# Performance work log

Hardware: AMD Instinct MI355X
Metric: run time of the kernel (lower is better)

## Reference

```python
import math
import jax
import jax.numpy as jnp
from jax import lax
import numpy as np

D_MODEL = 2048
BATCH = 4
SEQ = 2048
DEPTH = 2

CTX_LEN = 256
GRID_W = 64
EPS = 1e-6
N_BRANCH = 3

POOL_WINDOWS = (2, 4, 8, 16)
POOL_WIDTH = D_MODEL // 2
POOL_GROUP = POOL_WIDTH // len(POOL_WINDOWS)

DIFF_HEADS = 8
DIFF_HEAD_DIM = 64
DIFF_VDIM = 2 * DIFF_HEAD_DIM
DIFF_WIDTH = DIFF_HEADS * DIFF_VDIM
ROPE_THETA = 10000.0
Q_BLOCK = 128

GLA_HEADS = 4
GLA_DV = D_MODEL // 2 // GLA_HEADS
GLA_DK = GLA_DV // 2
GLA_KW = GLA_HEADS * GLA_DK
GLA_VW = GLA_HEADS * GLA_DV
GLA_RANK = 16
GLA_NORMALIZER = 16.0
GLA_CHUNK = 64

IN_SIZES = (POOL_WIDTH, POOL_WIDTH,
            DIFF_WIDTH, DIFF_WIDTH, DIFF_WIDTH, DIFF_WIDTH,
            GLA_KW, GLA_KW, GLA_VW, GLA_VW,
            GLA_RANK, GLA_RANK,
            N_BRANCH * D_MODEL)
D_IN = sum(IN_SIZES)


def split_in(z):
    idx = np.cumsum(IN_SIZES)[:-1].tolist()
    return jnp.split(z, idx, axis=-1)


def rms_norm(x, gain):
    xf = x.astype(jnp.float32)
    y = xf * lax.rsqrt(jnp.mean(xf * xf, axis=-1, keepdims=True) + EPS)
    return (y * gain.astype(jnp.float32)).astype(x.dtype)


def axial_rope(rows, cols):
    n_freq = DIFF_HEAD_DIM // 4
    inv = ROPE_THETA ** (-jnp.arange(n_freq, dtype=jnp.float32) / n_freq)
    ang = jnp.concatenate([rows.astype(jnp.float32)[:, None] * inv,
                           cols.astype(jnp.float32)[:, None] * inv], axis=-1)
    return jnp.cos(ang), jnp.sin(ang)


def apply_rope(t, cos, sin):
    half = DIFF_HEAD_DIM // 2
    tf = t.astype(jnp.float32)
    t1, t2 = tf[..., :half], tf[..., half:]
    cs = cos[None, :, None, None, :]
    sn = sin[None, :, None, None, :]
    return jnp.concatenate([t1 * cs - t2 * sn, t2 * cs + t1 * sn], axis=-1).astype(t.dtype)


def pool_mix(u, w_grp, scale):
    B, L, _ = u.shape
    uf = u.astype(jnp.float32)
    cs = jnp.concatenate([jnp.zeros_like(uf[:, :1]), jnp.cumsum(uf, axis=1)], axis=1)
    t = jnp.arange(L)
    groups = []
    for gi, w in enumerate(POOL_WINDOWS):
        sl = slice(gi * POOL_GROUP, (gi + 1) * POOL_GROUP)
        hi = jnp.clip(t + w // 2, 0, L)
        lo = jnp.clip(t - w // 2, 0, L)
        cnt = (hi - lo).astype(jnp.float32)[None, :, None]
        mean = (cs[:, hi, sl] - cs[:, lo, sl]) / cnt
        groups.append(mean - uf[:, :, sl])
    d = jnp.stack(groups, axis=2)
    y = jnp.einsum('blgc,gcd->blgd', d, w_grp.astype(jnp.float32)).reshape(B, L, POOL_WIDTH)
    return (y * scale.astype(jnp.float32)).astype(u.dtype)


def diff_attend(q, k, v, lam):
    s = jnp.einsum('bqhjd,bkhjd->bhjqk', q, k).astype(jnp.float32) * DIFF_HEAD_DIM ** -0.5
    p = jax.nn.softmax(s, axis=-1)
    a = p[:, :, 0] - lam * p[:, :, 1]
    return jnp.einsum('bhqk,bkhe->bqhe', a.astype(v.dtype), v)


def diff_post(o, subln, lambda_init):
    B, L = o.shape[:2]
    return (rms_norm(o, subln) * (1.0 - lambda_init)).reshape(B, L, DIFF_WIDTH)


def gla_log_decay(lr, w2, b):
    return jax.nn.log_sigmoid((lr @ w2 + b).astype(jnp.float32)) / GLA_NORMALIZER


def gla_chunk_scan(q, k, v, g, s0):
    B, L, H, _ = q.shape
    n = L // GLA_CHUNK
    C = GLA_CHUNK

    def chunks(t):
        return jnp.moveaxis(t.reshape(B, n, C, H, t.shape[-1]), 1, 0)

    lower = jnp.tril(jnp.ones((C, C), dtype=bool))[None, :, :, None, None]

    def step(s, inp):
        qc, kc, vc, gc = inp
        b = jnp.cumsum(gc, axis=1)
        o = jnp.einsum('bthk,bhkv->bthv', qc * jnp.exp(b), s)
        rel = jnp.exp(jnp.where(lower, b[:, :, None] - b[:, None], -jnp.inf))
        att = jnp.einsum('bthk,btshk,bshk->bhts', qc, rel, kc)
        o = o + jnp.einsum('bhts,bshv->bthv', att, vc)
        b_last = b[:, -1]
        s = s * jnp.exp(b_last)[..., None] + jnp.einsum(
            'bshk,bshv->bhkv', kc * jnp.exp(b_last[:, None] - b), vc)
        return s, o

    s, o = lax.scan(step, s0, (chunks(q), chunks(k), chunks(v), chunks(g)))
    return jnp.moveaxis(o, 0, 1).reshape(B, L, H, v.shape[-1]), s


def gla_final_state(k, v, g):
    b = jnp.cumsum(g, axis=1)
    return jnp.einsum('blhk,blhv->bhkv', k * jnp.exp(b[:, -1:] - b), v)


def gla_post(o, gain, gate):
    B, L = o.shape[:2]
    return rms_norm(o, gain).reshape(B, L, GLA_VW).astype(gate.dtype) * jax.nn.silu(gate)


def flip(t):
    return jnp.flip(t, axis=1)


def merge_branches(pool_o, diff_o, gla_o, mg, wbp, wbd, wbg, w_out):
    gp, gd, gg = jnp.split(jax.nn.sigmoid(mg), N_BRANCH, axis=-1)
    y = gp * (pool_o @ wbp) + gd * (diff_o @ wbd) + gg * (gla_o @ wbg)
    return y @ w_out


def hybrid_layer(x, ctx, c, c_ctx, cos, sin, norm_g, w_ada, b_ada, w_in, pool_w, pool_scale,
                 q_norm, k_norm, lam_q1, lam_k1, lam_q2, lam_k2, subln,
                 wgf, bgf, wgb, bgb, gla_norm, wbp, wbd, wbg, w_out,
                 lambda_init, need_ctx_out):
    B, L, _ = x.shape
    Lc = ctx.shape[1]
    shift, scale, gate = jnp.split(jax.nn.silu(c) @ w_ada + b_ada, 3, axis=-1)
    shift_c, scale_c, gate_c = jnp.split(jax.nn.silu(c_ctx) @ w_ada + b_ada, 3, axis=-1)
    h = rms_norm(x, norm_g) * (1.0 + scale[:, None]) + shift[:, None]
    hc = rms_norm(ctx, norm_g) * (1.0 + scale_c) + shift_c
    (pu, pg, dq, dk, dv, dg, gq, gk, gv, gg, glf, glb, mg) = split_in(h @ w_in)
    (pu_c, pg_c, dq_c, dk_c, dv_c, dg_c, gq_c, gk_c, gv_c, gg_c, glf_c, glb_c, mg_c) = split_in(hc @ w_in)

    pool_l = pool_mix(pu, pool_w, pool_scale) * jax.nn.silu(pg)

    def qk_heads(t, gain):
        return rms_norm(t.reshape(t.shape[0], t.shape[1], DIFF_HEADS, 2, DIFF_HEAD_DIM), gain)

    lam = (jnp.exp(jnp.sum(lam_q1.astype(jnp.float32) * lam_k1.astype(jnp.float32)))
           - jnp.exp(jnp.sum(lam_q2.astype(jnp.float32) * lam_k2.astype(jnp.float32)))
           + lambda_init)
    q_l = apply_rope(qk_heads(dq, q_norm), cos, sin)
    k_l = apply_rope(qk_heads(dk, k_norm), cos, sin)
    v_l = dv.reshape(B, L, DIFF_HEADS, DIFF_VDIM)
    k_c = qk_heads(dk_c, k_norm)
    v_c = dv_c.reshape(B, Lc, DIFF_HEADS, DIFF_VDIM)
    k_all = jnp.concatenate([k_c, k_l], axis=1)
    v_all = jnp.concatenate([v_c, v_l], axis=1)
    nb = L // Q_BLOCK
    qb = jnp.swapaxes(q_l.reshape(B, nb, Q_BLOCK, DIFF_HEADS, 2, DIFF_HEAD_DIM), 0, 1)
    o_l = lax.map(lambda qq: diff_attend(qq, k_all, v_all, lam), qb)
    o_l = jnp.swapaxes(o_l, 0, 1).reshape(B, L, DIFF_HEADS, DIFF_VDIM)
    diff_l = diff_post(o_l, subln, lambda_init) * jax.nn.silu(dg)

    def gla_inputs(tq, tk, tv, tlf, tlb):
        n = tq.shape[1]
        q_ = (tq.astype(jnp.float32) * GLA_DK ** -0.5).reshape(B, n, GLA_HEADS, GLA_DK)
        k_ = tk.astype(jnp.float32).reshape(B, n, GLA_HEADS, GLA_DK)
        v_ = tv.astype(jnp.float32).reshape(B, n, GLA_HEADS, GLA_DV)
        gf_ = gla_log_decay(tlf, wgf, bgf).reshape(B, n, GLA_HEADS, GLA_DK)
        gb_ = gla_log_decay(tlb, wgb, bgb).reshape(B, n, GLA_HEADS, GLA_DK)
        return q_, k_, v_, gf_, gb_

    ql, kl, vl, gfl, gbl = gla_inputs(gq, gk, gv, glf, glb)
    qc, kc, vc, gfc, gbc = gla_inputs(gq_c, gk_c, gv_c, glf_c, glb_c)
    s0 = jnp.zeros((B, GLA_HEADS, GLA_DK, GLA_DV), jnp.float32)
    if need_ctx_out:
        oc_f, s_f = gla_chunk_scan(qc, kc, vc, gfc, s0)
        oc_b, s_b = gla_chunk_scan(flip(qc), flip(kc), flip(vc), flip(gbc), s0)
        gla_c = gla_post(oc_f + flip(oc_b), gla_norm, gg_c)
    else:
        s_f = gla_final_state(kc, vc, gfc)
        s_b = gla_final_state(flip(kc), flip(vc), flip(gbc))
    ol_f, _ = gla_chunk_scan(ql, kl, vl, gfl, s_f)
    ol_b, _ = gla_chunk_scan(flip(ql), flip(kl), flip(vl), flip(gbl), s_b)
    gla_l = gla_post(ol_f + flip(ol_b), gla_norm, gg)

    x_new = x + gate[:, None] * merge_branches(pool_l, diff_l, gla_l, mg, wbp, wbd, wbg, w_out)
    if need_ctx_out:
        pool_c = pool_mix(pu_c, pool_w, pool_scale) * jax.nn.silu(pg_c)
        q_c = qk_heads(dq_c, q_norm)
        o_c = diff_attend(q_c, k_c, v_c, lam)
        diff_c = diff_post(o_c, subln, lambda_init) * jax.nn.silu(dg_c)
        ctx_new = ctx + gate_c * merge_branches(pool_c, diff_c, gla_c, mg_c, wbp, wbd, wbg, w_out)
    else:
        ctx_new = ctx
    return x_new, ctx_new


def setup_inputs(seed: int = 0) -> dict:
    key = jax.random.key(seed)
    ks = jax.random.split(key, 32)
    D = D_MODEL
    NL = DEPTH

    def nrm(k, shape, s):
        return jax.random.normal(k, shape, jnp.float32) * s

    return {
        "x": nrm(ks[0], (BATCH, SEQ, D), 1.0),
        "c": nrm(ks[1], (BATCH, D), 1.0),
        "ctx": nrm(ks[2], (BATCH, CTX_LEN, D), 1.0),
        "c_ctx": nrm(ks[3], (D,), 1.0),
        "norm_g": 1.0 + nrm(ks[4], (NL, D), 0.02),
        "w_ada": nrm(ks[5], (NL, D, 3 * D), 0.5 * D ** -0.5),
        "b_ada": nrm(ks[6], (NL, 3 * D), 0.01),
        "w_in": nrm(ks[7], (NL, D, D_IN), D ** -0.5),
        "pool_w": nrm(ks[8], (NL, len(POOL_WINDOWS), POOL_GROUP, POOL_GROUP), POOL_GROUP ** -0.5),
        "pool_scale": 1.0 + nrm(ks[9], (NL, POOL_WIDTH), 0.02),
        "diff_q_norm": 1.0 + nrm(ks[10], (NL, DIFF_HEAD_DIM), 0.02),
        "diff_k_norm": 1.0 + nrm(ks[11], (NL, DIFF_HEAD_DIM), 0.02),
        "diff_lam_q1": nrm(ks[12], (NL, DIFF_HEAD_DIM), 0.1),
        "diff_lam_k1": nrm(ks[13], (NL, DIFF_HEAD_DIM), 0.1),
        "diff_lam_q2": nrm(ks[14], (NL, DIFF_HEAD_DIM), 0.1),
        "diff_lam_k2": nrm(ks[15], (NL, DIFF_HEAD_DIM), 0.1),
        "diff_subln": 1.0 + nrm(ks[16], (NL, DIFF_VDIM), 0.02),
        "gla_w_gate_f": nrm(ks[17], (NL, GLA_RANK, GLA_KW), GLA_RANK ** -0.5),
        "gla_b_gate_f": nrm(ks[18], (NL, GLA_KW), 0.01),
        "gla_w_gate_b": nrm(ks[19], (NL, GLA_RANK, GLA_KW), GLA_RANK ** -0.5),
        "gla_b_gate_b": nrm(ks[20], (NL, GLA_KW), 0.01),
        "gla_norm": 1.0 + nrm(ks[21], (NL, GLA_DV), 0.02),
        "w_branch_pool": nrm(ks[22], (NL, POOL_WIDTH, D), POOL_WIDTH ** -0.5),
        "w_branch_diff": nrm(ks[23], (NL, DIFF_WIDTH, D), DIFF_WIDTH ** -0.5),
        "w_branch_gla": nrm(ks[24], (NL, GLA_VW, D), GLA_VW ** -0.5),
        "w_out": nrm(ks[25], (NL, D, D), D ** -0.5),
    }


def reference(x, c, ctx, c_ctx, norm_g, w_ada, b_ada, w_in, pool_w, pool_scale,
              diff_q_norm, diff_k_norm, diff_lam_q1, diff_lam_k1, diff_lam_q2, diff_lam_k2,
              diff_subln, gla_w_gate_f, gla_b_gate_f, gla_w_gate_b, gla_b_gate_b, gla_norm,
              w_branch_pool, w_branch_diff, w_branch_gla, w_out):
    L = x.shape[1]
# ... rest of the reference not shown
```

## Files before the change

### kernel.hip

```cpp
#include <hip/hip_runtime.h>
#include <hip/hip_cooperative_groups.h>
#include <cstdio>
#include <cstdint>
namespace cg = cooperative_groups;

#ifndef MK_N_LAUNCHES
#define MK_N_LAUNCHES 1
#endif

#define LAS __attribute__((address_space(3)))
typedef unsigned short bf16_t;
typedef short bf16x8 __attribute__((ext_vector_type(8)));
typedef float f32x4 __attribute__((ext_vector_type(4)));
typedef float f32x16 __attribute__((ext_vector_type(16)));
typedef unsigned u32x4 __attribute__((ext_vector_type(4)));
typedef unsigned u32x2 __attribute__((ext_vector_type(2)));

constexpr int DM = 2048, NB = 4, SEQ = 2048, LC = 256, ML = NB * SEQ, MC = NB * LC, MT = ML + MC;
constexpr int DIN = 15392, NZ = 15616;
constexpr int ZC_PU = 0, ZC_PG = 1024, ZC_DQ = 2048, ZC_DK = 3072, ZC_DV = 4096, ZC_DG = 5120, ZC_GQ = 6144, ZC_GK = 6656, ZC_GV = 7168, ZC_GG = 8192, ZC_LR = 9216, ZC_MG = 9472;
constexpr int LK = LC + SEQ;
constexpr float EPS = 1e-6f, LOG2E = 1.4426950408889634f;
constexpr int NPH = 15;

// ... 11 lines not shown
constexpr size_t OFF_KN = OFF_QNC + (size_t)MC * 1024 * 2;
constexpr size_t OFF_VT = OFF_KN + (size_t)MT * 1024 * 2;
constexpr size_t SZ_G = (size_t)MT * 512 * 2;
constexpr size_t OFF_GQ = OFF_VT + (size_t)MT * 1024 * 2;
constexpr size_t OFF_GK = OFF_GQ + 2 * SZ_G;
constexpr size_t OFF_GH = OFF_GK + 2 * SZ_G;
constexpr size_t OFF_DEC = OFF_GH + 2 * SZ_G;
constexpr size_t OFF_OF = OFF_DEC + (size_t)2 * 144 * 512 * 4;
constexpr size_t OFF_DPOOL = OFF_OF + 2 * (size_t)MT * 1024 * 2;
constexpr size_t OFF_POOLO = OFF_DPOOL + (size_t)MT * 1024 * 2;
constexpr size_t OFF_DIFFO = OFF_POOLO + (size_t)MT * 1024 * 2;
constexpr size_t OFF_GLAO = OFF_DIFFO + (size_t)MT * 1024 * 2;
constexpr size_t OFF_YACC = OFF_GLAO + (size_t)MT * 1024 * 2;
constexpr size_t OFF_X1 = OFF_YACC + (size_t)MT * DM * 4;
constexpr size_t OFF_PGATE = OFF_X1 + (size_t)MT * DM * 4;
constexpr size_t OFF_BAR = OFF_PGATE + (size_t)MT * 1024 * 2;
constexpr size_t BAR_BYTES = 16384;
constexpr size_t OFF_GVT = OFF_BAR + BAR_BYTES;
constexpr size_t WS_END = OFF_GVT + (size_t)MT * 1024 * 2;

constexpr int LDS_BYTES = 135168;

#define BID opaque_s((int)blockIdx.x)
__device__ __forceinline__ unsigned char* opaque_ptr(unsigned char* p) { asm volatile("" : "+s"(p)); return p; }
__device__ __forceinline__ int opaque_s(int v) { asm volatile("" : "+s"(v)); return v; }
__device__ __forceinline__ int opaque_tid() { int t = threadIdx.x; asm volatile("" : "+v"(t)); return t; }
typedef float f32x2_t __attribute__((ext_vector_type(2))); typedef __bf16 bf16x2_t __attribute__((ext_vector_type(2)));
__device__ __forceinline__ unsigned cvt_pk_bf16(float lo, float hi) { f32x2_t v = {lo, hi}; bf16x2_t b = __builtin_convertvector(v, bf16x2_t); return __builtin_bit_cast(unsigned, b); }
__device__ __forceinline__ bf16_t f2bf(float f) { return (bf16_t)(cvt_pk_bf16(f, 0.f) & 0xffffu); }
__device__ __forceinline__ float bf2f(bf16_t v) { return __builtin_bit_cast(float, (unsigned)v << 16); }
__device__ __forceinline__ float bflo(unsigned u) { return __builtin_bit_cast(float, u << 16); }
__device__ __forceinline__ float bfhi(unsigned u) { return __builtin_bit_cast(float, u & 0xffff0000u); }
__device__ __forceinline__ float silu_f(float x) { return x / (1.f + __expf(-x)); }
__device__ __forceinline__ float sigmoid_f(float x) { return 1.f / (1.f + __expf(-x)); }
__device__ __forceinline__ float logsig_f(float a) { return fminf(a, 0.f) - log1pf(__expf(-fabsf(a))); }
__device__ __forceinline__ float wave_sum(float v) {
#pragma unroll
    for (int o = 1; o < 64; o <<= 1) v += __shfl_xor(v, o);
    return v;
}
__device__ __forceinline__ float wave_max(float v) {
#pragma unroll
    for (int o = 1; o < 64; o <<= 1) v = fmaxf(v, __shfl_xor(v, o));
    return v;
}
__device__ __forceinline__ void unpack8(u32x4 w, float* f) { f[0] = bflo(w.x); f[1] = bfhi(w.x); f[2] = bflo(w.y); f[3] = bfhi(w.y); f[4] = bflo(w.z); f[5] = bfhi(w.z); f[6] = bflo(w.w); f[7] = bfhi(w.w); }

namespace pg8 {
constexpr int BM = 256, BK = 64, HALF = 128, HTB = HALF * BK * 2, STAGE_BYTES = 8 * HTB, NXCD = 8, WGM = 8;
__host__ __device__ __forceinline__ int lds_byte(int r, int c) { const int st = (r >> 4) * 2 + (c >> 5), rr = r & 15, cc = c & 31, ob = rr * 64 + cc * 2; return st * 1024 + (ob ^ (((ob >> 9) & 1) << 5)); }
__host__ __device__ __forceinline__ void stage_rc(int b, int& R, int& C) { const int st = b / 1024, sb = b % 1024, swz = sb ^ (((sb >> 9) & 1) << 5); R = (st >> 1) * 16 + swz / 64; C = (st & 1) * 32 + (swz % 64) / 2; }
__host__ __device__ __forceinline__ int perm32(int rho) { const int n = rho >> 4, i = rho & 15; return 8 * (i >> 2) + 4 * n + (i & 3); }

struct Unit { int pm, pn, seg; };
struct Gemm { const bf16_t* A; const bf16_t* Bt; int M, N, K; int lda, ldb; int a_pn_off; const bf16_t* A1; const bf16_t* A2; const bf16_t* B1; const bf16_t* B2; };

struct StaticOrder {
    int nM, nN, nwg, G, c;
    __host__ __device__ void init(int M, int N, int G_, int c_) { nM = M / BM; nN = N / BM; nwg = nM * nN; G = G_; c = c_; }
    __host__ __device__ bool next(int i, Unit& u) const {
        const long L = (long)i * G + c; if (L >= nwg) return false;
        int wgid = (int)L; { const int q = nwg / NXCD, r = nwg % NXCD, xcd = wgid % NXCD, off = wgid / NXCD; wgid = (xcd < r ? xcd * (q + 1) : r * (q + 1) + (xcd - r) * q) + off; }
        const int nig = WGM * nN, gid = wgid / nig, fm = gid * WGM, gsz = (nM - fm) < WGM ? (nM - fm) : WGM;
        u.pm = fm + ((wgid % nig) % gsz); u.pn = (wgid % nig) / gsz; u.seg = 0; return true;
    }
    __device__ __forceinline__ void a_ready(const Unit&) const {}
    __device__ __forceinline__ void done(const Unit&) const {}
};

struct SegOrder3 {
    StaticOrder base;
    __host__ __device__ bool next(int i, Unit& u) const { const int q = i / 3; if (!base.next(q, u)) return false; u.seg = i - 3 * q; return true; }
    __device__ __forceinline__ void a_ready(const Unit&) const {}
    __device__ __forceinline__ void done(const Unit&) const {}
};
struct EpiBf16 {
    static constexpr bool PERM = true, AFTER_DRAIN = false;
    bf16_t* O; int ldc;
    __device__ __forceinline__ void operator()(const f32x4 (&acc)[2][2][4][2], const Unit& u, int wr, int wc, int fr, int fq) const {
        const int row0 = u.pm * BM + wr * 64 + fr, col0 = u.pn * BM + wc * 32 + 8 * fq;
#pragma unroll
        for (int ai = 0; ai < 2; ++ai)
#pragma unroll
            for (int m = 0; m < 4; ++m) { bf16_t* rowp = O + (size_t)(row0 + ai * HALF + m * 16) * ldc + col0;
#pragma unroll
                for (int bj = 0; bj < 2; ++bj) { const f32x4 v0 = acc[ai][bj][m][0], v1 = acc[ai][bj][m][1];
                    u32x4 w; w.x = cvt_pk_bf16(v0[0], v0[1]); w.y = cvt_pk_bf16(v0[2], v0[3]); w.z = cvt_pk_bf16(v1[0], v1[1]); w.w = cvt_pk_bf16(v1[2], v1[3]);
                    *(u32x4*)(rowp + bj * HALF) = w; } }
    }
};

template <class Epi, class Sched, bool ALIGN_EPI = false, bool SP2 = false, int NSEG = 1>
// ... 209 lines not shown
        const float* xo = tile_row < ML ? xlat : (xctx - (size_t)ML * DM);
        const float* gm = mod + mr * 6144 + 4096;
#pragma unroll
        for (int ai = 0; ai < 2; ++ai)
#pragma unroll
            for (int m = 0; m < 4; ++m)
#pragma unroll
                for (int bj = 0; bj < 2; ++bj) {
                    const int row = row0 + ai * HALF + m * 16, col = col0 + bj * HALF;
                    const f32x4 g0 = *(const f32x4*)(gm + col), g1 = *(const f32x4*)(gm + col + 4);
                    const float* xp = xo + (size_t)row * DM + col;
                    const f32x4 r0 = *(const f32x4*)xp + g0 * acc[ai][bj][m][0], r1 = *(const f32x4*)(xp + 4) + g1 * acc[ai][bj][m][1];
                    float* op = xnew + (size_t)row * DM + col;
                    *(f32x4*)op = r0; *(f32x4*)(op + 4) = r1;
                    __builtin_amdgcn_sched_barrier(0);
                }
    }
};
}

struct Args { const float* in[26]; float* out; unsigned char* ws; int ph_lo, ph_hi; };
enum { I_X = 0, I_C, I_CTX, I_CCTX, I_NORMG, I_WADA, I_BADA, I_WIN, I_POOLW, I_POOLS, I_QNORM, I_KNORM, I_LQ1, I_LK1, I_LQ2, I_LK2, I_SUBLN, I_WGF, I_BGF, I_WGB, I_BGB, I_GLAN, I_WBP, I_WBD, I_WBG, I_WOUT };

__device__ __forceinline__ const float* inp(int i) { const float* const volatile __attribute__((address_space(4)))* kp = (const float* const volatile __attribute__((address_space(4)))*)__builtin_amdgcn_kernarg_segment_ptr(); return kp[i]; }
__device__ __forceinline__ float* arg_out() { float* const volatile __attribute__((address_space(4)))* kp = (float* const volatile __attribute__((address_space(4)))*)__builtin_amdgcn_kernarg_segment_ptr(); return kp[26]; }
__device__ __forceinline__ void transpose_item(const float* W, int K, int N, bf16_t* WT, int row_off, LAS float* scr, int kb, int nb, int lane) {
    const int k0 = 64 * kb, n0 = 32 * nb;
    float tv[32];
#pragma unroll
    for (int i = 0; i < 32; ++i) { const int kk = 2 * i + (lane >> 5); tv[i] = __builtin_nontemporal_load(W + (size_t)(k0 + kk) * N + n0 + (lane & 31)); }
#pragma unroll
    for (int i = 0; i < 32; ++i) { const int kk = 2 * i + (lane >> 5); scr[kk * 33 + (lane & 31)] = tv[i]; }
    asm volatile("s_waitcnt lgkmcnt(0)" ::: "memory");
    const int c = lane & 7;
#pragma unroll
    for (int j = 0; j < 4; ++j) { const int n = (lane >> 3) + 8 * j; const LAS float* s = scr + (8 * c) * 33 + n;
        u32x4 o; o.x = cvt_pk_bf16(s[0 * 33], s[1 * 33]); o.y = cvt_pk_bf16(s[2 * 33], s[3 * 33]); o.z = cvt_pk_bf16(s[4 * 33], s[5 * 33]); o.w = cvt_pk_bf16(s[6 * 33], s[7 * 33]);
        *(u32x4*)(WT + (size_t)(row_off + n0 + n) * K + k0 + 8 * c) = o; }
    asm volatile("s_waitcnt lgkmcnt(0)" ::: "memory");
}

__device__ __forceinline__ void phase_p0(const Args& a, LAS unsigned char* lds) {
    const int tid = opaque_tid(), lane = tid & 63, wave = __builtin_amdgcn_readfirstlane(tid >> 6), G = opaque_s(gridDim.x);
    unsigned char* ws = opaque_ptr(a.ws);
    {
        LAS float* sc = (LAS float*)(lds + 69632);
        LAS float* part = (LAS float*)(lds + 69632 + 40960);
        if (BID < 192) {
// ... 281 lines not shown
#pragma unroll
            for (int kk = 0; kk < 4; ++kk) { const bf16x8 af = *(const LAS bf16x8*)(lds + GL_Q + (16 * tt + fr) * 272 + (32 * kk + 8 * fq) * 2);
                const bf16x8 bfr = *(const LAS bf16x8*)(lds + GL_ST + (16 * vt + fr) * 272 + (32 * kk + 8 * fq) * 2);
                acc = __builtin_amdgcn_mfma_f32_16x16x32_bf16(af, bfr, acc, 0, 0, 0); }
#pragma unroll
            for (int kk = 0; kk < 2; ++kk) { const bf16x8 af = *(const LAS bf16x8*)(lds + GL_ATT + (16 * tt + fr) * 144 + (32 * kk + 8 * fq) * 2);
                const bf16x8 bfr = *(const LAS bf16x8*)(lds + GL_VT + (16 * vt + fr) * 144 + (32 * kk + 8 * fq) * 2);
                acc = __builtin_amdgcn_mfma_f32_16x16x32_bf16(af, bfr, acc, 0, 0, 0); }
            if (s >= 4 || need_ctx) {
#pragma unroll
                for (int j = 0; j < 4; ++j) od[(size_t)(rb + 16 * tt + 4 * fq + j) * 1024 + 16 * vt + fr] = f2bf(acc[j]); }
        }
        __syncthreads();
#pragma unroll
        for (int vt = 0; vt < 2; ++vt)
#pragma unroll
            for (int j = 0; j < 4; ++j) *(LAS bf16_t*)(lds + GL_ST + (16 * vt + 4 * fq + j) * 272 + (16 * w + fr) * 2) = f2bf(sacc[vt][j]);
    }
    __syncthreads();
#undef GLA_LOAD
}

constexpr int AT_BUF = 36864, AT_K = 0, AT_V = 18432;
__device__ __forceinline__ void attn_unit(LAS unsigned char* lds, const bf16_t* qbase, int Lq, int q0, const bf16_t* kbase, const bf16_t* vtbase, int nkeys,
                                          float c2, float lam, float post_scale, const float* subln, const bf16_t* dg, bf16_t* outp, int row0) {
    const int tid = opaque_tid(), lane = tid & 63, w = __builtin_amdgcn_readfirstlane(tid >> 6), q32 = lane & 31, hi = lane >> 5;
    const int j = w >> 2, qg = w & 3;
    bf16x8 qf[4];
#pragma unroll
    for (int kk = 0; kk < 4; ++kk) qf[kk] = *(const bf16x8*)(qbase + ((size_t)j * Lq + q0 + 32 * qg + q32) * 64 + 16 * kk + 8 * hi);
    f32x16 o[4];
#pragma unroll
    for (int vt = 0; vt < 4; ++vt)
#pragma unroll
        for (int r = 0; r < 16; ++r) o[vt][r] = 0.f;
    float lsum = 0.f;
    const int nt = nkeys >> 6;
    u32x4 skA[2], svA[2], skB[2], svB[2];
#define AT_LOAD(sk, sv, i) do { _Pragma("unroll") for (int _c = 0; _c < 2; ++_c) { const int _idx = tid + 512 * _c; \
        sk[_c] = *(const u32x4*)(kbase + ((size_t)(_idx >> 9) * LK + 64 * (i) + ((_idx & 511) >> 3)) * 64 + (_idx & 7) * 8); \
        sv[_c] = *(const u32x4*)(vtbase + (size_t)(_idx >> 3) * LK + 64 * (i) + (_idx & 7) * 8); } } while (0)
#define AT_STORE(sk, sv, p) do { _Pragma("unroll") for (int _c = 0; _c < 2; ++_c) { const int _idx = tid + 512 * _c; \
        *(LAS u32x4*)(lds + (p) * AT_BUF + AT_K + ((_idx >> 9) * 64 + ((_idx & 511) >> 3)) * 144 + (_idx & 7) * 16) = sk[_c]; \
        *(LAS u32x4*)(lds + (p) * AT_BUF + AT_V + (_idx >> 3) * 144 + (_idx & 7) * 16) = sv[_c]; } } while (0)
#define AT_TILE(p) do { \
        LAS unsigned char* Kb = lds + (p) * AT_BUF + AT_K + j * (64 * 144); LAS unsigned char* Vb = lds + (p) * AT_BUF + AT_V; \
        _Pragma("unroll") for (int kb = 0; kb < 2; ++kb) { \
            f32x16 s; \
            _Pragma("unroll") for (int r = 0; r < 16; ++r) s[r] = -c2; \
            _Pragma("unroll") for (int kk = 0; kk < 4; ++kk) { \
                const bf16x8 a0 = *(const LAS bf16x8*)(Kb + (32 * kb + q32) * 144 + (16 * kk + 8 * hi) * 2); \
                s = __builtin_amdgcn_mfma_f32_32x32x16_bf16(a0, qf[kk], s, 0, 0, 0); } \
            _Pragma("unroll") for (int r = 0; r < 16; ++r) { s[r] = __builtin_amdgcn_exp2f(s[r]); lsum += s[r]; } \
            _Pragma("unroll") for (int hf = 0; hf < 2; ++hf) { \
                const int ks = 2 * kb + hf; \
                u32x4 pw; \
                pw.x = cvt_pk_bf16(s[8 * hf + 0], s[8 * hf + 1]); pw.y = cvt_pk_bf16(s[8 * hf + 2], s[8 * hf + 3]); pw.z = cvt_pk_bf16(s[8 * hf + 4], s[8 * hf + 5]); pw.w = cvt_pk_bf16(s[8 * hf + 6], s[8 * hf + 7]); \
                const bf16x8 pb = __builtin_bit_cast(bf16x8, pw); \
                _Pragma("unroll") for (int vt = 0; vt < 4; ++vt) { \
                    const bf16x8 av = *(const LAS bf16x8*)(Vb + (32 * vt + q32) * 144 + (16 * ks + 8 * hi) * 2); \
                    o[vt] = __builtin_amdgcn_mfma_f32_32x32x16_bf16(av, pb, o[vt], 0, 0, 0); } } } } while (0)
    AT_LOAD(skA, svA, 0); AT_STORE(skA, svA, 0);
    AT_LOAD(skA, svA, 1);
    __syncthreads();
    for (int i = 0; i < nt; i += 2) {
        if (i + 2 < nt) AT_LOAD(skB, svB, i + 2);
        AT_TILE(0);
        AT_STORE(skA, svA, 1);
        __syncthreads();
        if (i + 3 < nt) AT_LOAD(skA, svA, i + 3);
        AT_TILE(1);
        if (i + 2 < nt) AT_STORE(skB, svB, 0);
        __syncthreads();
    }
#undef AT_TILE
#undef AT_LOAD
#undef AT_STORE
    lsum += __shfl_xor(lsum, 32);
    LAS float* xch = (LAS float*)lds + (size_t)qg * 4096 + lane;
    if (j == 1) {
        const float sc = lam / lsum;
#pragma unroll
        for (int vt = 0; vt < 4; ++vt)
#pragma unroll
            for (int r = 0; r < 16; ++r) xch[(vt * 16 + r) * 64] = o[vt][r] * sc;
    }
    __syncthreads();
    if (j == 0) {
        const float i0 = 1.f / lsum;
        float ss = 0.f;
#pragma unroll
        for (int vt = 0; vt < 4; ++vt)
#pragma unroll
            for (int r = 0; r < 16; ++r) { const float v = o[vt][r] * i0 - xch[(vt * 16 + r) * 64]; o[vt][r] = v; ss += v * v; }
        ss += __shfl_xor(ss, 32);
        const float rstd = rsqrtf(ss * (1.f / 128.f) + EPS) * post_scale;
        const size_t row = (size_t)row0 + 32 * qg + q32;
#pragma unroll
// ... 8 lines not shown
                u32x2 wv; wv.x = cvt_pk_bf16(r0, r1); wv.y = cvt_pk_bf16(r2, r3);
                *(u32x2*)(outp + row * 1024 + v0) = wv;
            }
    }
    __syncthreads();
}

__device__ __forceinline__ void phase_mix(const Args& a, int l, LAS unsigned char* lds) {
    const int G = opaque_s(gridDim.x);
    unsigned char* ws = opaque_ptr(a.ws);
    const bool need_ctx = (l == 0);
#ifndef NO_GLA
    for (int it = BID; it < 256; it += G) gla_unit(a, l, lds, ((it & 7) * 4 + (it >> 6)) * 8 + ((it >> 3) & 7));
#if defined(REPEAT_SUB) && REPEAT_SUB == 1
    for (int it = BID; it < 256; it += G) gla_unit(a, l, lds, it);
#endif
#endif
#ifndef NO_ATT
    {
        const float* scal = (const float*)(ws + OFF_SCAL) + l * 4;
        const float lam = scal[0], c2 = scal[1], post = 1.f - scal[2];
        const bf16_t* z = (const bf16_t*)(ws + OFF_Z);
        const int nun = 512 + (need_ctx ? 64 : 0);
#if defined(REPEAT_SUB) && REPEAT_SUB == 2
        for (int rep = 0; rep < 2; ++rep)
#endif
        for (int u = BID; u < nun; u += G) {
            if (u < 512) { const int vc = (u & 7) * 64 + (u >> 3), bh = vc >> 4, qb = vc & 15, b = bh >> 3, h = bh & 7;
                attn_unit(lds, (const bf16_t*)(ws + OFF_QN) + (size_t)bh * 2 * SEQ * 64, SEQ, 128 * qb, (const bf16_t*)(ws + OFF_KN) + (size_t)bh * 2 * LK * 64,
                          (const bf16_t*)(ws + OFF_VT) + (size_t)bh * 128 * LK, LK, c2, lam, post, inp(I_SUBLN) + l * 128, z + ZC_DG + h * 128, (bf16_t*)(ws + OFF_DIFFO) + h * 128, b * SEQ + 128 * qb);
            } else { const int uu = u - 512, bh = uu >> 1, qb = uu & 1, b = bh >> 3, h = bh & 7;
                attn_unit(lds, (const bf16_t*)(ws + OFF_QNC) + (size_t)bh * 2 * LC * 64, LC, 128 * qb, (const bf16_t*)(ws + OFF_KN) + (size_t)bh * 2 * LK * 64,
                          (const bf16_t*)(ws + OFF_VT) + (size_t)bh * 128 * LK, LC, c2, lam, post, inp(I_SUBLN) + l * 128, z + ZC_DG + h * 128, (bf16_t*)(ws + OFF_DIFFO) + h * 128, ML + b * LC + 128 * qb);
            }
        }
    }
#endif
#ifndef NO_POOL
    {
        const int Mrows = need_ctx ? MT : ML;
        pg8::Gemm g{(const bf16_t*)(ws + OFF_DPOOL), (const bf16_t*)(ws + OFF_POOLT + (size_t)l * SZ_POOLT), Mrows, 1024, 256, 1024, 256, 256};
        pg8::StaticOrder S; S.init(Mrows, 1024, G, BID);
        pg8::EpiPool E{(bf16_t*)(ws + OFF_POOLO), (const bf16_t*)(ws + OFF_PGATE)};
        pg8::gemm_phase<pg8::EpiPool, pg8::StaticOrder, true, true>(lds, g, S, E);
    }
#endif
}

__device__ __forceinline__ void phase_post(const Args& a, int l) {
    const int tid = opaque_tid(), lane = tid & 63, wave = tid >> 6, G = opaque_s(gridDim.x);
    const int gw = BID * 8 + wave, NGW = G * 8;
    unsigned char* ws = opaque_ptr(a.ws);
    const bf16_t* z = (const bf16_t*)(ws + OFF_Z);
    const bf16_t* of = (const bf16_t*)(ws + OFF_OF); const bf16_t* ob = of + (size_t)MT * 1024;
    bf16_t* go = (bf16_t*)(ws + OFF_GLAO);
// ... 68 lines not shown
        unsigned nloc = b.st[0], nx = b.st[1];
        if (nloc == 0u) { xcd_barrier_complete(bar, b.x, nloc, nx); b.st[0] = nloc; b.st[1] = nx; }
        const unsigned old = xb_add(&bar[XB_XSUB(b.x)], 1u);
        const unsigned gen = old / nloc;
        if (old + 1u == (gen + 1u) * nloc) {
            __builtin_amdgcn_fence(__ATOMIC_RELEASE, "agent");
            asm volatile("s_waitcnt vmcnt(0)" ::: "memory");
            const unsigned og = xb_add(&bar[XB_TOP], 1u);
            const unsigned tg = og / nx;
            if (og + 1u == (tg + 1u) * nx) xb_add(&bar[XB_TOPGEN], 1u);
            else XB_SPIN(xb_ld(&bar[XB_TOPGEN]) == tg, bar);
            __builtin_amdgcn_fence(__ATOMIC_ACQUIRE, "agent");
            xb_add(&bar[XB_XGEN(b.x)], 1u);
            asm volatile("s_waitcnt vmcnt(0)" ::: "memory");
        } else {
            XB_SPIN(xb_ld(&bar[XB_XGEN(b.x)]) == gen, bar);
            __builtin_amdgcn_fence(__ATOMIC_ACQUIRE, "agent");
            asm volatile("s_waitcnt vmcnt(0)" ::: "memory");
        }
    }
    __syncthreads();
}

__global__ void __launch_bounds__(512, 2) hybrid_fwd(Args a) {
    extern __shared__ __attribute__((aligned(16))) unsigned char smem[];
    LAS unsigned char* lds = (LAS unsigned char*)smem;
    cg::grid_group grid = cg::this_grid();
    volatile LAS unsigned* bst = (volatile LAS unsigned*)(lds + 131072 + 512);
    if (threadIdx.x < 2) bst[threadIdx.x] = 0u;
    __syncthreads();
    const XcdBarrier xbar = xcd_barrier_post((unsigned*)(a.ws + OFF_BAR), bst);
#ifndef REPEAT_K
#define REPEAT_K -1
#endif
    for (int ph2 = 2 * a.ph_lo; ph2 < 2 * a.ph_hi; ++ph2) {
        const int ph = ph2 >> 1;
        if (ph2 & 1) { if (REPEAT_K < 0) continue; if (!((ph == 0 && REPEAT_K == 7) || (ph > 0 && (ph - 1) % 7 == REPEAT_K))) continue; }
        else if (ph > a.ph_lo) { if (ph == a.ph_lo + 1) grid.sync(); else xcd_barrier(xbar); }
        unsigned char* ws = opaque_ptr(a.ws);
        const int G = opaque_s(gridDim.x);
#ifndef KMASK
#define KMASK 0xff
#endif
        if (ph == 0) { if (KMASK & 128) phase_p0(a, lds); continue; }
        const int l = (ph - 1) / 7, k = (ph - 1) % 7;
        const int Mout = (l == 0) ? MT : ML;
        if (k == 0) { if (KMASK & 1) phase_norm(a, l); }
        else if (k == 1) { if (KMASK & 2) {
            pg8::Gemm g{(const bf16_t*)(ws + OFF_H), (const bf16_t*)(ws + OFF_WIN + (size_t)l * SZ_WIN), MT, NZ, DM, DM, DM, 0};
            pg8::StaticOrder S; S.init(MT, NZ, G, BID);
            pg8::EpiBf16 E{(bf16_t*)(ws + OFF_Z), NZ};
            pg8::gemm_phase<pg8::EpiBf16, pg8::StaticOrder, true, true>(lds, g, S, E);
        } }
        else if (k == 2) { if (KMASK & 4) phase_prep(a, l, lds); }
        else if (k == 3) { if (KMASK & 8) phase_mix(a, l, lds); }
        else if (k == 4) { if (KMASK & 16) phase_post(a, l); }
        else if (k == 5) { if (KMASK & 32) {
            pg8::SegOrder3 S; S.base.init(Mout, DM, G, BID);
            const bf16_t* wb = (const bf16_t*)(ws + OFF_WB + (size_t)l * SZ_WB);
            pg8::Gemm g{(const bf16_t*)(ws + OFF_POOLO), wb, Mout, DM, 1024, 1024, 1024, 0,
                        (const bf16_t*)(ws + OFF_DIFFO), (const bf16_t*)(ws + OFF_GLAO), wb + (size_t)DM * 1024, wb + (size_t)2 * DM * 1024};
            pg8::EpiMerge3 E{(bf16_t*)(ws + OFF_H), (const bf16_t*)(ws + OFF_Z) + ZC_MG};
            pg8::gemm_phase<pg8::EpiMerge3, pg8::SegOrder3, true, true, 3>(lds, g, S, E);
        } }
        else if (KMASK & 64) {
            pg8::Gemm g{(const bf16_t*)(ws + OFF_H), (const bf16_t*)(ws + OFF_WOUT + (size_t)l * SZ_WOUT), Mout, DM, DM, DM, DM, 0};
            pg8::StaticOrder S; S.init(Mout, DM, G, BID);
            pg8::EpiOut E{l == 0 ? inp(I_X) : (const float*)(ws + OFF_X1), l == 0 ? inp(I_CTX) : (const float*)(ws + OFF_X1) + (size_t)ML * DM,
                          l == 0 ? (float*)(ws + OFF_X1) : arg_out(), (const float*)(ws + OFF_MOD) + (size_t)l * 5 * 6144};
            pg8::gemm_phase<pg8::EpiOut, pg8::StaticOrder, true, true>(lds, g, S, E);
        }
    }
}

extern "C" void kernel_launch(void* const* d_in, const int* in_sizes, int n_in, void* d_out, int out_size, void* d_ws, size_t ws_size, hipStream_t stream) {
    static int grid = 0;
    if (grid == 0) {
        if (n_in != 26 || out_size != ML * DM || ws_size < WS_END) { fprintf(stderr, "kernel_launch: expected 26 inputs, out %d, ws >= %zu; got n_in %d out %d ws %zu\n", ML * DM, (size_t)WS_END, n_in, out_size, ws_size); grid = -1; return; }
        int dev = 0, cus = 0, per_cu = 0;
        if (hipGetDevice(&dev) != hipSuccess || hipDeviceGetAttribute(&cus, hipDeviceAttributeMultiprocessorCount, dev) != hipSuccess) { grid = -1; return; }
        if (hipFuncSetAttribute((const void*)hybrid_fwd, hipFuncAttributeMaxDynamicSharedMemorySize, LDS_BYTES) != hipSuccess) { fprintf(stderr, "kernel_launch: hipFuncSetAttribute failed\n"); grid = -1; return; }
        if (hipOccupancyMaxActiveBlocksPerMultiprocessor(&per_cu, (const void*)hybrid_fwd, 512, LDS_BYTES) != hipSuccess || per_cu < 1) { fprintf(stderr, "kernel_launch: occupancy query says %d blocks per CU\n", per_cu); (void)hipGetLastError(); grid = -1; return; }
        grid = cus;
    }
    if (grid < 0) return;
    if (hipMemsetAsync((char*)d_ws + OFF_BAR, 0, BAR_BYTES, stream) != hipSuccess) { fprintf(stderr, "kernel_launch: memset of the barrier words failed\n"); return; }
    Args a{};
    for (int i = 0; i < 26; ++i) a.in[i] = (const float*)d_in[i];
    a.out = (float*)d_out; a.ws = (unsigned char*)d_ws;
    const int nl = MK_N_LAUNCHES;
    for (int li = 0; li < nl; ++li) {
        a.ph_lo = (nl == 1) ? 0 : li; a.ph_hi = (nl == 1) ? NPH : li + 1;
        void* args[] = {&a};
        const hipError_t e = hipLaunchCooperativeKernel((const void*)hybrid_fwd, dim3(grid), dim3(512), args, LDS_BYTES, stream);
        if (e != hipSuccess) { fprintf(stderr, "kernel_launch: cooperative launch %d failed: %s (grid %d)\n", li, hipGetErrorString(e), grid); break; }
    }
}
```

Measured before the change: 2.631 ms.

## Unroll layers at compile time, skip unused ctx GEMM tiles, re-pipeline attention

Replaces the runtime phase-dispatch loop with a templated per-layer function, so each layer is compiled with constant layer index. In the last layer, the input-projection GEMM visits only the context-row tiles whose output columns are still needed. The attention inner loop now preloads K/V fragments into registers around the MFMAs and uses a single staging buffer. It also picks a no-shift exp2 variant when the softmax offset is small, and marks pointers as global address space so the compiler can use global rather than flat memory instructions. These changes cut redundant GEMM work and dispatch/flat-address overhead, at the cost of more register pressure and a hard-coded tile list that must match the column layout.

After: 2.530 ms. -3.8%, faster.

```diff
diff --git a/kernel.hip b/kernel.hip
--- a/kernel.hip
+++ b/kernel.hip
@@ -57,7 +57,8 @@
 constexpr int LDS_BYTES = 135168;
 
 #define BID opaque_s((int)blockIdx.x)
-__device__ __forceinline__ unsigned char* opaque_ptr(unsigned char* p) { asm volatile("" : "+s"(p)); return p; }
+#define GAS __attribute__((address_space(1)))
+__device__ __forceinline__ unsigned char* opaque_ptr(unsigned char* p) { GAS unsigned char* q = (GAS unsigned char*)p; asm volatile("" : "+s"(q)); return (unsigned char*)q; }
 __device__ __forceinline__ int opaque_s(int v) { asm volatile("" : "+s"(v)); return v; }
 __device__ __forceinline__ int opaque_tid() { int t = threadIdx.x; asm volatile("" : "+v"(t)); return t; }
 typedef float f32x2_t __attribute__((ext_vector_type(2))); typedef __bf16 bf16x2_t __attribute__((ext_vector_type(2)));
@@ -103,6 +104,18 @@
     __device__ __forceinline__ void done(const Unit&) const {}
 };
 
+struct CtxSkipOrder {
+    StaticOrder base; int nbase;
+    __host__ __device__ void init(int G_, int c_) { base.init(ML, NZ, G_, c_); nbase = base.nwg; }
+    __host__ __device__ bool next(int i, Unit& u) const {
+        const long L = (long)i * base.G + base.c;
+        if (L < nbase) return base.next(i, u);
+        const int e = (int)(L - nbase); if (e >= 4 * 15) return false;
+        const int j = e % 15; u.pm = 32 + e / 15; u.pn = j < 8 ? 12 + j : (j < 14 ? 18 + j : 36); u.seg = 0; return true;
+    }
+    __device__ __forceinline__ void a_ready(const Unit&) const {}
+    __device__ __forceinline__ void done(const Unit&) const {}
+};
 struct SegOrder3 {
     StaticOrder base;
     __host__ __device__ bool next(int i, Unit& u) const { const int q = i / 3; if (!base.next(q, u)) return false; u.seg = i - 3 * q; return true; }
@@ -358,8 +371,8 @@
 struct Args { const float* in[26]; float* out; unsigned char* ws; int ph_lo, ph_hi; };
 enum { I_X = 0, I_C, I_CTX, I_CCTX, I_NORMG, I_WADA, I_BADA, I_WIN, I_POOLW, I_POOLS, I_QNORM, I_KNORM, I_LQ1, I_LK1, I_LQ2, I_LK2, I_SUBLN, I_WGF, I_BGF, I_WGB, I_BGB, I_GLAN, I_WBP, I_WBD, I_WBG, I_WOUT };
 
-__device__ __forceinline__ const float* inp(int i) { const float* const volatile __attribute__((address_space(4)))* kp = (const float* const volatile __attribute__((address_space(4)))*)__builtin_amdgcn_kernarg_segment_ptr(); return kp[i]; }
-__device__ __forceinline__ float* arg_out() { float* const volatile __attribute__((address_space(4)))* kp = (float* const volatile __attribute__((address_space(4)))*)__builtin_amdgcn_kernarg_segment_ptr(); return kp[26]; }
+__device__ __forceinline__ const float* inp(int i) { const float* const volatile __attribute__((address_space(4)))* kp = (const float* const volatile __attribute__((address_space(4)))*)__builtin_amdgcn_kernarg_segment_ptr(); const GAS float* q = (const GAS float*)kp[i]; asm volatile("" : "+s"(q)); return (const float*)q; }
+__device__ __forceinline__ float* arg_out() { float* const volatile __attribute__((address_space(4)))* kp = (float* const volatile __attribute__((address_space(4)))*)__builtin_amdgcn_kernarg_segment_ptr(); GAS float* q = (GAS float*)kp[26]; asm volatile("" : "+s"(q)); return (float*)q; }
 __device__ __forceinline__ void transpose_item(const float* W, int K, int N, bf16_t* WT, int row_off, LAS float* scr, int kb, int nb, int lane) {
     const int k0 = 64 * kb, n0 = 32 * nb;
     float tv[32];
@@ -687,6 +700,7 @@
 }
 
 constexpr int AT_BUF = 36864, AT_K = 0, AT_V = 18432;
+template <bool SHIFT>
 __device__ __forceinline__ void attn_unit(LAS unsigned char* lds, const bf16_t* qbase, int Lq, int q0, const bf16_t* kbase, const bf16_t* vtbase, int nkeys,
                                           float c2, float lam, float post_scale, const float* subln, const bf16_t* dg, bf16_t* outp, int row0) {
     const int tid = opaque_tid(), lane = tid & 63, w = __builtin_amdgcn_readfirstlane(tid >> 6), q32 = lane & 31, hi = lane >> 5;
@@ -701,44 +715,53 @@
         for (int r = 0; r < 16; ++r) o[vt][r] = 0.f;
     float lsum = 0.f;
     const int nt = nkeys >> 6;
-    u32x4 skA[2], svA[2], skB[2], svB[2];
+    u32x4 skA[2], svA[2];
 #define AT_LOAD(sk, sv, i) do { _Pragma("unroll") for (int _c = 0; _c < 2; ++_c) { const int _idx = tid + 512 * _c; \
         sk[_c] = *(const u32x4*)(kbase + ((size_t)(_idx >> 9) * LK + 64 * (i) + ((_idx & 511) >> 3)) * 64 + (_idx & 7) * 8); \
         sv[_c] = *(const u32x4*)(vtbase + (size_t)(_idx >> 3) * LK + 64 * (i) + (_idx & 7) * 8); } } while (0)
 #define AT_STORE(sk, sv, p) do { _Pragma("unroll") for (int _c = 0; _c < 2; ++_c) { const int _idx = tid + 512 * _c; \
         *(LAS u32x4*)(lds + (p) * AT_BUF + AT_K + ((_idx >> 9) * 64 + ((_idx & 511) >> 3)) * 144 + (_idx & 7) * 16) = sk[_c]; \
         *(LAS u32x4*)(lds + (p) * AT_BUF + AT_V + (_idx >> 3) * 144 + (_idx & 7) * 16) = sv[_c]; } } while (0)
+#define AT_KF(kb, kk) (*(const LAS bf16x8*)(Kb + (32 * (kb) + q32) * 144 + (16 * (kk) + 8 * hi) * 2))
+#define AT_VF(ks, vt) (*(const LAS bf16x8*)(Vb + (32 * (vt) + q32) * 144 + (16 * (ks) + 8 * hi) * 2))
 #define AT_TILE(p) do { \
         LAS unsigned char* Kb = lds + (p) * AT_BUF + AT_K + j * (64 * 144); LAS unsigned char* Vb = lds + (p) * AT_BUF + AT_V; \
+        bf16x8 kf[4], vf[4], vg[4]; \
+        _Pragma("unroll") for (int kk = 0; kk < 4; ++kk) kf[kk] = AT_KF(0, kk); \
         _Pragma("unroll") for (int kb = 0; kb < 2; ++kb) { \
+            _Pragma("unroll") for (int vt = 0; vt < 4; ++vt) vf[vt] = AT_VF(2 * kb, vt); \
+            __builtin_amdgcn_sched_barrier(0); \
             f32x16 s; \
-            _Pragma("unroll") for (int r = 0; r < 16; ++r) s[r] = -c2; \
-            _Pragma("unroll") for (int kk = 0; kk < 4; ++kk) { \
-                const bf16x8 a0 = *(const LAS bf16x8*)(Kb + (32 * kb + q32) * 144 + (16 * kk + 8 * hi) * 2); \
-                s = __builtin_amdgcn_mfma_f32_32x32x16_bf16(a0, qf[kk], s, 0, 0, 0); } \
-            _Pragma("unroll") for (int r = 0; r < 16; ++r) { s[r] = __builtin_amdgcn_exp2f(s[r]); lsum += s[r]; } \
-            _Pragma("unroll") for (int hf = 0; hf < 2; ++hf) { \
-                const int ks = 2 * kb + hf; \
-                u32x4 pw; \
-                pw.x = cvt_pk_bf16(s[8 * hf + 0], s[8 * hf + 1]); pw.y = cvt_pk_bf16(s[8 * hf + 2], s[8 * hf + 3]); pw.z = cvt_pk_bf16(s[8 * hf + 4], s[8 * hf + 5]); pw.w = cvt_pk_bf16(s[8 * hf + 6], s[8 * hf + 7]); \
-                const bf16x8 pb = __builtin_bit_cast(bf16x8, pw); \
-                _Pragma("unroll") for (int vt = 0; vt < 4; ++vt) { \
-                    const bf16x8 av = *(const LAS bf16x8*)(Vb + (32 * vt + q32) * 144 + (16 * ks + 8 * hi) * 2); \
-                    o[vt] = __builtin_amdgcn_mfma_f32_32x32x16_bf16(av, pb, o[vt], 0, 0, 0); } } } } while (0)
+            _Pragma("unroll") for (int r = 0; r < 16; ++r) s[r] = 0.f; \
+            _Pragma("unroll") for (int kk = 0; kk < 4; ++kk) s = __builtin_amdgcn_mfma_f32_32x32x16_bf16(kf[kk], qf[kk], s, 0, 0, 0); \
+            __builtin_amdgcn_sched_barrier(0); \
+            _Pragma("unroll") for (int vt = 0; vt < 4; ++vt) vg[vt] = AT_VF(2 * kb + 1, vt); \
+            if (kb == 0) { _Pragma("unroll") for (int kk = 0; kk < 4; ++kk) kf[kk] = AT_KF(1, kk); } \
+            __builtin_amdgcn_sched_barrier(0); \
+            _Pragma("unroll") for (int r = 0; r < 16; ++r) { s[r] = __builtin_amdgcn_exp2f(SHIFT ? s[r] - c2 : s[r]); lsum += s[r]; } \
+            u32x4 pw0, pw1; \
+            pw0.x = cvt_pk_bf16(s[0], s[1]); pw0.y = cvt_pk_bf16(s[2], s[3]); pw0.z = cvt_pk_bf16(s[4], s[5]); pw0.w = cvt_pk_bf16(s[6], s[7]); \
+            pw1.x = cvt_pk_bf16(s[8], s[9]); pw1.y = cvt_pk_bf16(s[10], s[11]); pw1.z = cvt_pk_bf16(s[12], s[13]); pw1.w = cvt_pk_bf16(s[14], s[15]); \
+            const bf16x8 pb0 = __builtin_bit_cast(bf16x8, pw0), pb1 = __builtin_bit_cast(bf16x8, pw1); \
+            _Pragma("unroll") for (int vt = 0; vt < 4; ++vt) o[vt] = __builtin_amdgcn_mfma_f32_32x32x16_bf16(vf[vt], pb0, o[vt], 0, 0, 0); \
+            _Pragma("unroll") for (int vt = 0; vt < 4; ++vt) o[vt] = __builtin_amdgcn_mfma_f32_32x32x16_bf16(vg[vt], pb1, o[vt], 0, 0, 0); \
+            __builtin_amdgcn_sched_barrier(0); \
+        } } while (0)
     AT_LOAD(skA, svA, 0); AT_STORE(skA, svA, 0);
-    AT_LOAD(skA, svA, 1);
     __syncthreads();
     for (int i = 0; i < nt; i += 2) {
-        if (i + 2 < nt) AT_LOAD(skB, svB, i + 2);
+        AT_LOAD(skA, svA, i + 1);
         AT_TILE(0);
         AT_STORE(skA, svA, 1);
         __syncthreads();
-        if (i + 3 < nt) AT_LOAD(skA, svA, i + 3);
+        if (i + 2 < nt) AT_LOAD(skA, svA, i + 2);
         AT_TILE(1);
-        if (i + 2 < nt) AT_STORE(skB, svB, 0);
+        if (i + 2 < nt) AT_STORE(skA, svA, 0);
         __syncthreads();
     }
 #undef AT_TILE
+#undef AT_KF
+#undef AT_VF
 #undef AT_LOAD
 #undef AT_STORE
     lsum += __shfl_xor(lsum, 32);
@@ -793,15 +816,17 @@
         const float lam = scal[0], c2 = scal[1], post = 1.f - scal[2];
         const bf16_t* z = (const bf16_t*)(ws + OFF_Z);
         const int nun = 512 + (need_ctx ? 64 : 0);
+        const bool big = c2 > 48.f;
+#define ATTN_UNIT(...) do { if (big) attn_unit<true>(__VA_ARGS__); else attn_unit<false>(__VA_ARGS__); } while (0)
 #if defined(REPEAT_SUB) && REPEAT_SUB == 2
         for (int rep = 0; rep < 2; ++rep)
 #endif
         for (int u = BID; u < nun; u += G) {
             if (u < 512) { const int vc = (u & 7) * 64 + (u >> 3), bh = vc >> 4, qb = vc & 15, b = bh >> 3, h = bh & 7;
-                attn_unit(lds, (const bf16_t*)(ws + OFF_QN) + (size_t)bh * 2 * SEQ * 64, SEQ, 128 * qb, (const bf16_t*)(ws + OFF_KN) + (size_t)bh * 2 * LK * 64,
+                ATTN_UNIT(lds, (const bf16_t*)(ws + OFF_QN) + (size_t)bh * 2 * SEQ * 64, SEQ, 128 * qb, (const bf16_t*)(ws + OFF_KN) + (size_t)bh * 2 * LK * 64,
                           (const bf16_t*)(ws + OFF_VT) + (size_t)bh * 128 * LK, LK, c2, lam, post, inp(I_SUBLN) + l * 128, z + ZC_DG + h * 128, (bf16_t*)(ws + OFF_DIFFO) + h * 128, b * SEQ + 128 * qb);
             } else { const int uu = u - 512, bh = uu >> 1, qb = uu & 1, b = bh >> 3, h = bh & 7;
-                attn_unit(lds, (const bf16_t*)(ws + OFF_QNC) + (size_t)bh * 2 * LC * 64, LC, 128 * qb, (const bf16_t*)(ws + OFF_KN) + (size_t)bh * 2 * LK * 64,
+                ATTN_UNIT(lds, (const bf16_t*)(ws + OFF_QNC) + (size_t)bh * 2 * LC * 64, LC, 128 * qb, (const bf16_t*)(ws + OFF_KN) + (size_t)bh * 2 * LK * 64,
                           (const bf16_t*)(ws + OFF_VT) + (size_t)bh * 128 * LK, LC, c2, lam, post, inp(I_SUBLN) + l * 128, z + ZC_DG + h * 128, (bf16_t*)(ws + OFF_DIFFO) + h * 128, ML + b * LC + 128 * qb);
             }
         }
@@ -916,6 +941,49 @@
     __syncthreads();
 }
 
+#ifndef REPEAT_K
+#define REPEAT_K -1
+#endif
+#define SEAM() do { XcdBarrier xb; xb.bar = (unsigned*)(opaque_ptr(a.ws) + OFF_BAR); xb.x = xb_xcc_id(); xb.st = (volatile LAS unsigned*)(lds + 131072 + 512); xcd_barrier(xb); } while (0)
+#define REP(k) for (int rep_ = 0; rep_ < (REPEAT_K == (k) ? 2 : 1); ++rep_)
+template <int l> __device__ __forceinline__ void run_layer(const Args& a, LAS unsigned char* lds) {
+    constexpr int Mout = (l == 0) ? MT : ML;
+    REP(0) phase_norm(a, l);
+    SEAM();
+    REP(1) {
+        unsigned char* ws = opaque_ptr(a.ws); const int G = opaque_s(gridDim.x);
+        pg8::Gemm g{(const bf16_t*)(ws + OFF_H), (const bf16_t*)(ws + OFF_WIN + (size_t)l * SZ_WIN), MT, NZ, DM, DM, DM, 0};
+        pg8::EpiBf16 E{(bf16_t*)(ws + OFF_Z), NZ};
+        if (l == 0) { pg8::StaticOrder S; S.init(MT, NZ, G, BID); pg8::gemm_phase<pg8::EpiBf16, pg8::StaticOrder, true, true>(lds, g, S, E); }
+        else { pg8::CtxSkipOrder S; S.init(G, BID); pg8::gemm_phase<pg8::EpiBf16, pg8::CtxSkipOrder, true, true>(lds, g, S, E); }
+    }
+    SEAM();
+    REP(2) phase_prep(a, l, lds);
+    SEAM();
+    REP(3) phase_mix(a, l, lds);
+    SEAM();
+    REP(4) phase_post(a, l);
+    SEAM();
+    REP(5) {
+        unsigned char* ws = opaque_ptr(a.ws); const int G = opaque_s(gridDim.x);
+        pg8::SegOrder3 S; S.base.init(Mout, DM, G, BID);
+        const bf16_t* wb = (const bf16_t*)(ws + OFF_WB + (size_t)l * SZ_WB);
+        pg8::Gemm g{(const bf16_t*)(ws + OFF_POOLO), wb, Mout, DM, 1024, 1024, 1024, 0,
+                    (const bf16_t*)(ws + OFF_DIFFO), (const bf16_t*)(ws + OFF_GLAO), wb + (size_t)DM * 1024, wb + (size_t)2 * DM * 1024};
+        pg8::EpiMerge3 E{(bf16_t*)(ws + OFF_H), (const bf16_t*)(ws + OFF_Z) + ZC_MG};
+        pg8::gemm_phase<pg8::EpiMerge3, pg8::SegOrder3, true, true, 3>(lds, g, S, E);
+    }
+    SEAM();
+    REP(6) {
+        unsigned char* ws = opaque_ptr(a.ws); const int G = opaque_s(gridDim.x);
+        pg8::Gemm g{(const bf16_t*)(ws + OFF_H), (const bf16_t*)(ws + OFF_WOUT + (size_t)l * SZ_WOUT), Mout, DM, DM, DM, DM, 0};
+        pg8::StaticOrder S; S.init(Mout, DM, G, BID);
+        pg8::EpiOut E{l == 0 ? inp(I_X) : (const float*)(ws + OFF_X1), l == 0 ? inp(I_CTX) : (const float*)(ws + OFF_X1) + (size_t)ML * DM,
+                      l == 0 ? (float*)(ws + OFF_X1) : arg_out(), (const float*)(ws + OFF_MOD) + (size_t)l * 5 * 6144};
+        pg8::gemm_phase<pg8::EpiOut, pg8::StaticOrder, true, true>(lds, g, S, E);
+    }
+}
+
 __global__ void __launch_bounds__(512, 2) hybrid_fwd(Args a) {
     extern __shared__ __attribute__((aligned(16))) unsigned char smem[];
     LAS unsigned char* lds = (LAS unsigned char*)smem;
@@ -923,48 +991,12 @@
     volatile LAS unsigned* bst = (volatile LAS unsigned*)(lds + 131072 + 512);
     if (threadIdx.x < 2) bst[threadIdx.x] = 0u;
     __syncthreads();
-    const XcdBarrier xbar = xcd_barrier_post((unsigned*)(a.ws + OFF_BAR), bst);
-#ifndef REPEAT_K
-#define REPEAT_K -1
-#endif
-    for (int ph2 = 2 * a.ph_lo; ph2 < 2 * a.ph_hi; ++ph2) {
-        const int ph = ph2 >> 1;
-        if (ph2 & 1) { if (REPEAT_K < 0) continue; if (!((ph == 0 && REPEAT_K == 7) || (ph > 0 && (ph - 1) % 7 == REPEAT_K))) continue; }
-        else if (ph > a.ph_lo) { if (ph == a.ph_lo + 1) grid.sync(); else xcd_barrier(xbar); }
-        unsigned char* ws = opaque_ptr(a.ws);
-        const int G = opaque_s(gridDim.x);
-#ifndef KMASK
-#define KMASK 0xff
-#endif
-        if (ph == 0) { if (KMASK & 128) phase_p0(a, lds); continue; }
-        const int l = (ph - 1) / 7, k = (ph - 1) % 7;
-        const int Mout = (l == 0) ? MT : ML;
-        if (k == 0) { if (KMASK & 1) phase_norm(a, l); }
-        else if (k == 1) { if (KMASK & 2) {
-            pg8::Gemm g{(const bf16_t*)(ws + OFF_H), (const bf16_t*)(ws + OFF_WIN + (size_t)l * SZ_WIN), MT, NZ, DM, DM, DM, 0};
-            pg8::StaticOrder S; S.init(MT, NZ, G, BID);
-            pg8::EpiBf16 E{(bf16_t*)(ws + OFF_Z), NZ};
-            pg8::gemm_phase<pg8::EpiBf16, pg8::StaticOrder, true, true>(lds, g, S, E);
-        } }
-        else if (k == 2) { if (KMASK & 4) phase_prep(a, l, lds); }
-        else if (k == 3) { if (KMASK & 8) phase_mix(a, l, lds); }
-        else if (k == 4) { if (KMASK & 16) phase_post(a, l); }
-        else if (k == 5) { if (KMASK & 32) {
-            pg8::SegOrder3 S; S.base.init(Mout, DM, G, BID);
-            const bf16_t* wb = (const bf16_t*)(ws + OFF_WB + (size_t)l * SZ_WB);
-            pg8::Gemm g{(const bf16_t*)(ws + OFF_POOLO), wb, Mout, DM, 1024, 1024, 1024, 0,
-                        (const bf16_t*)(ws + OFF_DIFFO), (const bf16_t*)(ws + OFF_GLAO), wb + (size_t)DM * 1024, wb + (size_t)2 * DM * 1024};
-            pg8::EpiMerge3 E{(bf16_t*)(ws + OFF_H), (const bf16_t*)(ws + OFF_Z) + ZC_MG};
-            pg8::gemm_phase<pg8::EpiMerge3, pg8::SegOrder3, true, true, 3>(lds, g, S, E);
-        } }
-        else if (KMASK & 64) {
-            pg8::Gemm g{(const bf16_t*)(ws + OFF_H), (const bf16_t*)(ws + OFF_WOUT + (size_t)l * SZ_WOUT), Mout, DM, DM, DM, DM, 0};
-            pg8::StaticOrder S; S.init(Mout, DM, G, BID);
-            pg8::EpiOut E{l == 0 ? inp(I_X) : (const float*)(ws + OFF_X1), l == 0 ? inp(I_CTX) : (const float*)(ws + OFF_X1) + (size_t)ML * DM,
-                          l == 0 ? (float*)(ws + OFF_X1) : arg_out(), (const float*)(ws + OFF_MOD) + (size_t)l * 5 * 6144};
-            pg8::gemm_phase<pg8::EpiOut, pg8::StaticOrder, true, true>(lds, g, S, E);
-        }
-    }
+    (void)xcd_barrier_post((unsigned*)(a.ws + OFF_BAR), bst);
+    REP(7) phase_p0(a, lds);
+    grid.sync();
+    run_layer<0>(a, lds);
+    SEAM();
+    run_layer<1>(a, lds);
 }
 
 extern "C" void kernel_launch(void* const* d_in, const int* in_sizes, int n_in, void* d_out, int out_size, void* d_ws, size_t ws_size, hipStream_t stream) {
@@ -982,11 +1014,8 @@
     Args a{};
     for (int i = 0; i < 26; ++i) a.in[i] = (const float*)d_in[i];
     a.out = (float*)d_out; a.ws = (unsigned char*)d_ws;
-    const int nl = MK_N_LAUNCHES;
-    for (int li = 0; li < nl; ++li) {
-        a.ph_lo = (nl == 1) ? 0 : li; a.ph_hi = (nl == 1) ? NPH : li + 1;
-        void* args[] = {&a};
-        const hipError_t e = hipLaunchCooperativeKernel((const void*)hybrid_fwd, dim3(grid), dim3(512), args, LDS_BYTES, stream);
-        if (e != hipSuccess) { fprintf(stderr, "kernel_launch: cooperative launch %d failed: %s (grid %d)\n", li, hipGetErrorString(e), grid); break; }
-    }
-}
+    a.ph_lo = 0; a.ph_hi = NPH;
+    void* args[] = {&a};
+    const hipError_t e = hipLaunchCooperativeKernel((const void*)hybrid_fwd, dim3(grid), dim3(512), args, LDS_BYTES, stream);
+    if (e != hipSuccess) fprintf(stderr, "kernel_launch: cooperative launch failed: %s (grid %d)\n", hipGetErrorString(e), grid);
+}
```
